# Kernel optimization log

Hardware: AMD Instinct MI355X
Metric: run time of the kernel (lower is better)

The kernel has to match this reference:

```python
import jax, jax.numpy as jnp
from jax import lax

D_MODEL = 1024
BATCH = 2
SEQ = 8192
DEPTH = 2

GRID_W = 64
CTX_LEN = 256
HEAD_DIM = 64
N_HEADS_A = 8
N_KV_A = 2
N_HEADS_B = 8
N_HEADS_C = 8
N_KV_C = 2
MIX_WIDTH = HEAD_DIM * (N_HEADS_A + N_HEADS_B + N_HEADS_C)
Q_BLOCK = 128
NB_ROWS = 8
NB_COLS = 16
WINDOW = 128
ROPE_THETA = 10000.0
EPS = 1e-6
IN_SIZES = (
    N_HEADS_A * HEAD_DIM, N_KV_A * HEAD_DIM, N_KV_A * HEAD_DIM,
    N_HEADS_B * HEAD_DIM, N_HEADS_B * HEAD_DIM, N_HEADS_B * HEAD_DIM,
    N_HEADS_C * HEAD_DIM, N_KV_C * HEAD_DIM, N_KV_C * HEAD_DIM,
    MIX_WIDTH,
)
IN_WIDTH = sum(IN_SIZES)


def rmsnorm(x, w):
    xf = x.astype(jnp.float32)
    y = xf * lax.rsqrt(jnp.mean(xf * xf, axis=-1, keepdims=True) + EPS)
    return y.astype(x.dtype) * w


def softmax_f32(s, dtype):
    return jax.nn.softmax(s.astype(jnp.float32), axis=-1).astype(dtype)


def heads(z, h):
    return z.reshape(z.shape[:-1] + (h, HEAD_DIM))


def split_cols(z):
    outs, off = [], 0
    for sz in IN_SIZES:
        outs.append(z[..., off:off + sz])
        off += sz
    return outs


def axial_rope(n, dtype):
    t = jnp.arange(n, dtype=jnp.int32)
    rows = (t // GRID_W).astype(jnp.float32)
    cols = (t % GRID_W).astype(jnp.float32)
    n_freq = HEAD_DIM // 4
    freq = ROPE_THETA ** (-jnp.arange(n_freq, dtype=jnp.float32) / n_freq)
    ang = jnp.concatenate([rows[:, None] * freq, cols[:, None] * freq], axis=-1)
    return jnp.cos(ang).astype(dtype), jnp.sin(ang).astype(dtype)


def apply_rope(x, cos, sin):
    x1, x2 = jnp.split(x, 2, axis=-1)
    c = cos[None, :, None, :]
    s = sin[None, :, None, :]
    return jnp.concatenate([x1 * c - x2 * s, x1 * s + x2 * c], axis=-1)


def global_gqa(q, k, v, qc, kc, vc, cos, sin, qn, kn, need_ctx):
    B, N = q.shape[0], q.shape[1]
    C = qc.shape[1]
    G = N_HEADS_A // N_KV_A
    scale = HEAD_DIM ** -0.5
    q = apply_rope(rmsnorm(heads(q, N_HEADS_A), qn), cos, sin) * scale
    k = apply_rope(rmsnorm(heads(k, N_KV_A), kn), cos, sin)
    v = heads(v, N_KV_A)
    qc = rmsnorm(heads(qc, N_HEADS_A), qn) * scale
    kc = rmsnorm(heads(kc, N_KV_A), kn)
    vc = heads(vc, N_KV_A)
    k_all = jnp.concatenate([k, kc], axis=1)
    v_all = jnp.concatenate([v, vc], axis=1)
    nblk = N // Q_BLOCK
    qb = q.reshape(B, nblk, Q_BLOCK, N_KV_A, G, HEAD_DIM).transpose(1, 0, 2, 3, 4, 5)

    def block(qi):
        s = jnp.einsum('bqhgd,bkhd->bhgqk', qi, k_all)
        p = softmax_f32(s, v_all.dtype)
        return jnp.einsum('bhgqk,bkhd->bqhgd', p, v_all)

    y = lax.map(block, qb).transpose(1, 0, 2, 3, 4, 5).reshape(B, N, N_HEADS_A * HEAD_DIM)
    yc = None
    if need_ctx:
        qcg = qc.reshape(B, C, N_KV_A, G, HEAD_DIM)
        p = softmax_f32(jnp.einsum('bqhgd,bkhd->bhgqk', qcg, kc), vc.dtype)
        yc = jnp.einsum('bhgqk,bkhd->bqhgd', p, vc).reshape(B, C, N_HEADS_A * HEAD_DIM)
    return y, yc


def neighbourhood_attn(q, k, v, qc, kc, vc, rpb, need_ctx):
    B, N = q.shape[0], q.shape[1]
    C = qc.shape[1]
    H = N_HEADS_B
    scale = HEAD_DIM ** -0.5
    rows = N // GRID_W
    kh = min(NB_ROWS, rows)
    kw = NB_COLS
    t = jnp.arange(N, dtype=jnp.int32)
    r = t // GRID_W
    col = t % GRID_W
    rs = jnp.clip(r - kh // 2, 0, rows - kh)
    cs = jnp.clip(col - kw // 2, 0, GRID_W - kw)
    key_r = rs[:, None, None] + jnp.arange(kh, dtype=jnp.int32)[None, :, None]
    key_c = cs[:, None, None] + jnp.arange(kw, dtype=jnp.int32)[None, None, :]
    idx = (key_r * GRID_W + key_c).reshape(N, kh * kw)
    rel = ((key_r - r[:, None, None] + NB_ROWS - 1) * (2 * NB_COLS - 1)
           + (key_c - col[:, None, None] + NB_COLS - 1)).reshape(N, kh * kw)
    rpb_flat = rpb.reshape(H, -1)
    q = heads(q, H) * scale
    k = heads(k, H)
    v = heads(v, H)
    qc = heads(qc, H) * scale
    kc = heads(kc, H)
    vc = heads(vc, H)
    nblk = N // Q_BLOCK
    kn = kh * kw
    xs = (q.reshape(B, nblk, Q_BLOCK, H, HEAD_DIM).transpose(1, 0, 2, 3, 4),
          idx.reshape(nblk, Q_BLOCK, kn), rel.reshape(nblk, Q_BLOCK, kn))

    def block(args):
        qi, ii, ri = args
        kg = jnp.take(k, ii, axis=1)
        vg = jnp.take(v, ii, axis=1)
        s_nb = jnp.einsum('bqhd,bqkhd->bhqk', qi, kg) + jnp.take(rpb_flat, ri, axis=1)[None]
        s_ctx = jnp.einsum('bqhd,bchd->bhqc', qi, kc)
        p = softmax_f32(jnp.concatenate([s_nb, s_ctx], axis=-1), v.dtype)
        return (jnp.einsum('bhqk,bqkhd->bqhd', p[..., :kn], vg)
                + jnp.einsum('bhqc,bchd->bqhd', p[..., kn:], vc))

    y = lax.map(block, xs).transpose(1, 0, 2, 3, 4).reshape(B, N, H * HEAD_DIM)
    yc = None
    if need_ctx:
        p = softmax_f32(jnp.einsum('bqhd,bchd->bhqc', qc, kc), vc.dtype)
        yc = jnp.einsum('bhqc,bchd->bqhd', p, vc).reshape(B, C, H * HEAD_DIM)
    return y, yc


def window_gqa(q, k, v, qc, kc, vc, cos, sin, sink, need_ctx):
    B, N = q.shape[0], q.shape[1]
    C = qc.shape[1]
    G = N_HEADS_C // N_KV_C
    scale = HEAD_DIM ** -0.5
    q = (apply_rope(heads(q, N_HEADS_C), cos, sin) * scale).reshape(B, N, N_KV_C, G, HEAD_DIM)
    k = apply_rope(heads(k, N_KV_C), cos, sin)
    v = heads(v, N_KV_C)
    qc = (heads(qc, N_HEADS_C) * scale).reshape(B, C, N_KV_C, G, HEAD_DIM)
    kc = heads(kc, N_KV_C)
    vc = heads(vc, N_KV_C)
    pad = ((0, 0), (WINDOW, WINDOW), (0, 0), (0, 0))
    kp = jnp.pad(k, pad)
    vp = jnp.pad(v, pad)
    span = Q_BLOCK + 2 * WINDOW
    sink_l = sink.astype(jnp.float32).reshape(N_KV_C, G)
    neg = jnp.finfo(jnp.float32).min
    nblk = N // Q_BLOCK
    qs = q.reshape(B, nblk, Q_BLOCK, N_KV_C, G, HEAD_DIM).transpose(1, 0, 2, 3, 4, 5)

    def block(args):
        i, qi = args
        start = i * Q_BLOCK
        kb = lax.dynamic_slice_in_dim(kp, start, span, axis=1)
        vb = lax.dynamic_slice_in_dim(vp, start, span, axis=1)
        qpos = start + jnp.arange(Q_BLOCK, dtype=jnp.int32)
        kpos = start - WINDOW + jnp.arange(span, dtype=jnp.int32)
        valid = (jnp.abs(qpos[:, None] - kpos[None, :]) <= WINDOW) & (kpos >= 0)[None, :] & (kpos < N)[None, :]
        s = jnp.where(valid, jnp.einsum('bqhgd,bkhd->bhgqk', qi, kb).astype(jnp.float32), neg)
        s_ctx = jnp.einsum('bqhgd,bkhd->bhgqk', qi, kc).astype(jnp.float32)
        s_sink = jnp.broadcast_to(sink_l[None, :, :, None, None], s.shape[:-1] + (1,))
        p = softmax_f32(jnp.concatenate([s, s_ctx, s_sink], axis=-1), v.dtype)
        return (jnp.einsum('bhgqk,bkhd->bqhgd', p[..., :span], vb)
                + jnp.einsum('bhgqk,bkhd->bqhgd', p[..., span:span + C], vc))

    y = lax.map(block, (jnp.arange(nblk, dtype=jnp.int32), qs))
    y = y.transpose(1, 0, 2, 3, 4, 5).reshape(B, N, N_HEADS_C * HEAD_DIM)
    yc = None
    if need_ctx:
        s = jnp.einsum('bqhgd,bkhd->bhgqk', qc, kc).astype(jnp.float32)
        s_sink = jnp.broadcast_to(sink_l[None, :, :, None, None], s.shape[:-1] + (1,))
        p = softmax_f32(jnp.concatenate([s, s_sink], axis=-1), vc.dtype)
        yc = jnp.einsum('bhgqk,bkhd->bqhgd', p[..., :C], vc).reshape(B, C, N_HEADS_C * HEAD_DIM)
    return y, yc


def layer(x, cx, c_silu, cctx_silu, norm_w, ada_w, ada_b, w_in, w_out, qn, kn, rpb, sink, cos, sin, need_ctx):
    mod = c_silu @ ada_w + ada_b
    mod_c = cctx_silu @ ada_w + ada_b
    shift, scale, gate = jnp.split(mod, 3, axis=-1)
    shift_c, scale_c, gate_c = jnp.split(mod_c, 3, axis=-1)
    hx = rmsnorm(x, norm_w) * (1 + scale[:, None, :]) + shift[:, None, :]
    hc = rmsnorm(cx, norm_w) * (1 + scale_c) + shift_c
    px = split_cols(hx @ w_in)
    pc = split_cols(hc @ w_in)
    ya, yca = global_gqa(px[0], px[1], px[2], pc[0], pc[1], pc[2], cos, sin, qn, kn, need_ctx)
    yb, ycb = neighbourhood_attn(px[3], px[4], px[5], pc[3], pc[4], pc[5], rpb, need_ctx)
    yc_, ycc = window_gqa(px[6], px[7], px[8], pc[6], pc[7], pc[8], cos, sin, sink, need_ctx)
    ux = jnp.concatenate([ya, yb, yc_], axis=-1) * jax.nn.silu(px[9])
    x = x + gate[:, None, :] * (ux @ w_out)
    if need_ctx:
        uc = jnp.concatenate([yca, ycb, ycc], axis=-1) * jax.nn.silu(pc[9])
        cx = cx + gate_c * (uc @ w_out)
    return x, cx


def setup_inputs(seed: int = 0) -> dict:
    key = jax.random.key(seed)
    ks = jax.random.split(key, 14)
    f32 = jnp.float32
    n_rel = (2 * NB_ROWS - 1, 2 * NB_COLS - 1)
    return {
        "x": jax.random.normal(ks[0], (BATCH, SEQ, D_MODEL), f32),
        "c": jax.random.normal(ks[1], (BATCH, D_MODEL), f32),
        "ctx": jax.random.normal(ks[2], (BATCH, CTX_LEN, D_MODEL), f32),
        "c_ctx": jax.random.normal(ks[3], (D_MODEL,), f32),
        "norm_w": 1.0 + 0.05 * jax.random.normal(ks[4], (DEPTH, D_MODEL), f32),
        "ada_w": jax.random.normal(ks[5], (DEPTH, D_MODEL, 3 * D_MODEL), f32) * D_MODEL ** -0.5,
        "ada_b": 0.02 * jax.random.normal(ks[6], (DEPTH, 3 * D_MODEL), f32),
        "w_in": jax.random.normal(ks[7], (DEPTH, D_MODEL, IN_WIDTH), f32) * D_MODEL ** -0.5,
        "w_out": jax.random.normal(ks[8], (DEPTH, MIX_WIDTH, D_MODEL), f32) * MIX_WIDTH ** -0.5,
        "q_norm_a": 1.0 + 0.05 * jax.random.normal(ks[9], (DEPTH, HEAD_DIM), f32),
        "k_norm_a": 1.0 + 0.05 * jax.random.normal(ks[10], (DEPTH, HEAD_DIM), f32),
        "rpb_b": 0.1 * jax.random.normal(ks[11], (DEPTH, N_HEADS_B) + n_rel, f32),
        "sink_c": 0.5 * jax.random.normal(ks[12], (DEPTH, N_HEADS_C), f32),
        "final_norm_w": 1.0 + 0.05 * jax.random.normal(ks[13], (D_MODEL,), f32),
    }


def reference(x, c, ctx, c_ctx, norm_w, ada_w, ada_b, w_in, w_out, q_norm_a, k_norm_a, rpb_b, sink_c, final_norm_w):
    n_tok = x.shape[1]
    cos, sin = axial_rope(n_tok, x.dtype)
    c_silu = jax.nn.silu(c)
    cctx_silu = jax.nn.silu(c_ctx)
    cx = ctx
    for l in range(DEPTH):
        x, cx = layer(x, cx, c_silu, cctx_silu, norm_w[l], ada_w[l], ada_b[l], w_in[l], w_out[l],
                      q_norm_a[l], k_norm_a[l], rpb_b[l], sink_c[l], cos, sin, l < DEPTH - 1)
    return rmsnorm(x, final_norm_w)
```

## Files before the change

### kernel.hip

```cpp
#include <hip/hip_runtime.h>
#include <cstdint>
#include <cstdio>

typedef unsigned short bf16_t;
typedef short bf16x8 __attribute__((ext_vector_type(8)));
typedef float f32x4 __attribute__((ext_vector_type(4)));
typedef unsigned u32x4 __attribute__((ext_vector_type(4)));
#define GAS __attribute__((address_space(1)))
#define LAS __attribute__((address_space(3)))

constexpr int DM = 1024, NB = 2, SEQ = 8192, CTX = 256;
constexpr int ML = NB * SEQ;
constexpr int MT = ML + NB * CTX;
constexpr int NIN = 4608, MIX = 1536;
constexpr int C_QA = 0, C_KA = 512, C_VA = 640, C_QB = 768, C_KB = 1280, C_VB = 1792, C_QC = 2304, C_KC = 2816, C_VC = 2944, C_G = 3072;
constexpr float LOG2E = 1.4426950408889634f;
constexpr float QSCALE = 0.125f * LOG2E;
constexpr float EPS = 1e-6f;
constexpr int NWAVES = 8, NTHREADS = 512;
#ifndef MK_PER_PHASE
#define MK_PER_PHASE 0
#endif
#ifndef PROBE_REP
#define PROBE_REP 0
#endif
constexpr int NPHASES = 10;

constexpr size_t MiB = 1u << 20;
constexpr size_t WS_CTL = 0, CTL_ZERO_BYTES = 1 * MiB;
constexpr size_t WS_MOD = 65536;
constexpr size_t WS_TAB = 1 * MiB;
constexpr size_t WS_WTIN = 4 * MiB;
constexpr size_t WS_WTOUT = 22 * MiB;
constexpr size_t WS_XCTX = 28 * MiB;
constexpr size_t WS_HXU = 32 * MiB;
constexpr size_t WS_P = 82 * MiB;
constexpr size_t WS_END = WS_P + (size_t)MT * NIN * 2;
static_assert(WS_END <= 256 * MiB, "ws map");
constexpr int CW_BAR = 4096;
constexpr int RING_BYTES = 131072, LDSCTL_OFF = RING_BYTES, MISC_OFF = LDSCTL_OFF + 320, LDS_BYTES = 147456;

__device__ __forceinline__ unsigned f2bf(float f) { unsigned u = __builtin_bit_cast(unsigned, f); return (u + 0x7fffu + ((u >> 16) & 1u)) >> 16; }
__device__ __forceinline__ float bf2f(unsigned h) { return __builtin_bit_cast(float, h << 16); }
__device__ __forceinline__ unsigned pk2(float lo, float hi) { return f2bf(lo) | (f2bf(hi) << 16); }
__device__ __forceinline__ float silu_f(float v) { return v / (1.f + __expf(-v)); }
template <int M> __device__ __forceinline__ float swz_xor(float v) { return __builtin_bit_cast(float, __builtin_amdgcn_ds_swizzle(__builtin_bit_cast(int, v), (M << 10) | 0x1f)); }
__device__ __forceinline__ void swap32(float v, float& lo, float& hi) { float a = v, b = v; asm volatile("s_nop 1\n\tv_permlane32_swap_b32 %0, %1" : "+v"(a), "+v"(b)); lo = a; hi = b; }
__device__ __forceinline__ float half_sum(float v) { float a, b; swap32(v, a, b); return a + b; }
__device__ __forceinline__ float half_max(float v) { float a, b; swap32(v, a, b); return fmaxf(a, b); }
__device__ __forceinline__ float wave_sum(float v) {
    v += swz_xor<1>(v); v += swz_xor<2>(v); v += swz_xor<4>(v); v += swz_xor<8>(v); v += swz_xor<16>(v);
    return half_sum(v);
}
__device__ __forceinline__ float wave_max(float v) {
    v = fmaxf(v, swz_xor<1>(v)); v = fmaxf(v, swz_xor<2>(v)); v = fmaxf(v, swz_xor<4>(v)); v = fmaxf(v, swz_xor<8>(v)); v = fmaxf(v, swz_xor<16>(v));
    return half_max(v);
}
#define LDS_WAIT() asm volatile("s_waitcnt lgkmcnt(0)" ::: "memory")
__device__ __forceinline__ int lane_id_fresh() { int l; asm volatile("v_mbcnt_lo_u32_b32 %0, -1, 0\n\tv_mbcnt_hi_u32_b32 %0, -1, %0" : "=v"(l)); return l; }

#define XB_TMO      128
#define XB_XCNT(j)  (256  + 64 * (j))
#define XB_XSUB(j)  (1280 + 64 * (j))
#define XB_XGEN(j)  (2304 + 64 * (j))
#define XB_TOP      3328
#define XB_TOPGEN   3392
#define XCD_BAR_WORDS 3456
#define XB_SPIN_CAP (1u << 18)
__device__ __forceinline__ unsigned xb_ld(unsigned* p)              { return __hip_atomic_load(p, __ATOMIC_RELAXED, __HIP_MEMORY_SCOPE_AGENT); }
__device__ __forceinline__ unsigned xb_add(unsigned* p, unsigned v) { return __hip_atomic_fetch_add(p, v, __ATOMIC_RELAXED, __HIP_MEMORY_SCOPE_AGENT); }
// ... 42 lines not shown
        } else {
            XB_SPIN(xb_ld(&bar[XB_XGEN(b.x)]) == gen, bar);
            __builtin_amdgcn_fence(__ATOMIC_ACQUIRE, "agent");
            asm volatile("s_waitcnt vmcnt(0)" ::: "memory");
        }
    }
    __syncthreads();
}

namespace pg8 {
#define PG8_LAS __attribute__((address_space(3)))
typedef unsigned short bf16_t;
typedef short bf16x8 __attribute__((ext_vector_type(8)));
typedef float f32x4 __attribute__((ext_vector_type(4)));
typedef unsigned u32x4 __attribute__((ext_vector_type(4)));
constexpr int BM = 256, BK = 64, HALF = 128, HTB = HALF * BK * 2  , STAGE_BYTES = 8 * HTB, NXCD = 8, WGM = 8;

__host__ __device__ __forceinline__ int lds_byte(int r, int c) { const int st = (r >> 4) * 2 + (c >> 5), rr = r & 15, cc = c & 31, ob = rr * 64 + cc * 2; return st * 1024 + (ob ^ (((ob >> 9) & 1) << 5)); }
__host__ __device__ __forceinline__ void stage_rc(int b, int& R, int& C) { const int st = b / 1024, sb = b % 1024, swz = sb ^ (((sb >> 9) & 1) << 5); R = (st >> 1) * 16 + swz / 64; C = (st & 1) * 32 + (swz % 64) / 2; }
__host__ __device__ __forceinline__ int perm32(int rho) { const int n = rho >> 4, i = rho & 15; return 8 * (i >> 2) + 4 * n + (i & 3); }

struct Unit { int pm, pn; };
struct Gemm { const bf16_t* A; const bf16_t* Bt; int M, N, K; };

struct StaticOrder {
    int nM, nN, nwg, G, c;
    __host__ __device__ void init(int M, int N, int G_, int c_) { nM = M / BM; nN = N / BM; nwg = nM * nN; G = G_; c = c_; }
    __host__ __device__ bool next(int i, Unit& u) const {
        const long L = (long)i * G + c; if (L >= nwg) return false;
        int wgid = (int)L; { const int q = nwg / NXCD, r = nwg % NXCD, xcd = wgid % NXCD, off = wgid / NXCD; wgid = (xcd < r ? xcd * (q + 1) : r * (q + 1) + (xcd - r) * q) + off; }
        const int nig = WGM * nN, gid = wgid / nig, fm = gid * WGM, gsz = (nM - fm) < WGM ? (nM - fm) : WGM;
        u.pm = fm + ((wgid % nig) % gsz); u.pn = (wgid % nig) / gsz; return true;
    }
    __device__ __forceinline__ void a_ready(const Unit&) const {}
    __device__ __forceinline__ void done(const Unit&) const {}
};
__device__ __forceinline__ unsigned cvt_pk_bf16(float lo, float hi) { unsigned r; asm volatile("v_cvt_pk_bf16_f32 %0, %1, %2" : "=v"(r) : "v"(lo), "v"(hi)); return r; }
typedef float f32x2 __attribute__((ext_vector_type(2)));
struct EpiIn {
    static constexpr bool PERM = true, AFTER_DRAIN = false;
    bf16_t* P; const float* qn; const float* kn; const float* tab;
    __device__ __forceinline__ void operator()(const f32x4 (&acc)[2][2][4][2], const Unit& u, int wr, int wc, int fr, int fq) const {
        const int col0 = u.pn * BM + wc * 64;
        int kind;
        if (col0 < 512) kind = 1; else if (col0 < 640) kind = 2; else if (col0 < 768) kind = 0; else if (col0 < 1280) kind = 3; else if (col0 < 2304) kind = 0;
        else if (col0 < 2816) kind = 4; else if (col0 < 2944) kind = 5; else if (col0 < 3072) kind = 0; else kind = 6;
        kind = __builtin_amdgcn_readfirstlane(kind);
        const bool latent = u.pm < 64;
        const bool do_norm = kind == 1 || kind == 2, do_rope = (kind == 1 || kind == 2 || kind == 4 || kind == 5) && latent, do_scale = kind == 1 || kind == 3 || kind == 4;
        f32x4 wlo[2], whi[2];
        if (do_norm) { const float* w = kind == 1 ? qn : kn;
#pragma unroll
            for (int n = 0; n < 2; ++n) { wlo[n] = *(const f32x4*)(w + 8 * fq + 4 * n); whi[n] = *(const f32x4*)(w + 32 + 8 * fq + 4 * n); } }
#pragma unroll
        for (int ai = 0; ai < 2; ++ai)
#pragma unroll
            for (int m = 0; m < 4; ++m) {
                const int row = u.pm * BM + ai * HALF + wr * 64 + m * 16 + fr;
                f32x4 lo[2], hi[2];
#pragma unroll
                for (int n = 0; n < 2; ++n) { lo[n] = acc[ai][0][m][n]; hi[n] = acc[ai][1][m][n]; }
                if (do_norm) {
                    float ss = 0.f;
#pragma unroll
                    for (int n = 0; n < 2; ++n)
#pragma unroll
                        for (int j = 0; j < 4; ++j) ss += lo[n][j] * lo[n][j] + hi[n][j] * hi[n][j];
                    ss += swz_xor<16>(ss); ss = half_sum(ss);
                    const float rstd = rsqrtf(ss * (1.f / 64.f) + 1e-6f);
#pragma unroll
                    for (int n = 0; n < 2; ++n) { lo[n] = lo[n] * rstd * wlo[n]; hi[n] = hi[n] * rstd * whi[n]; }
                }
                if (do_rope) {
                    const int pr = (4 * u.pm + 2 * ai + wr) & 127, pc = 16 * m + fr;
                    const int pos = fq < 2 ? pr : pc;
                    const float* tp = tab + (pos * 16 + 8 * (fq & 1)) * 2;
#pragma unroll
                    for (int n = 0; n < 2; ++n) {
                        const f32x4 t0 = *(const f32x4*)(tp + 8 * n), t1 = *(const f32x4*)(tp + 8 * n + 4);
                        const float cs[4] = {t0[0], t0[2], t1[0], t1[2]}, sn[4] = {t0[1], t0[3], t1[1], t1[3]};
#pragma unroll
                        for (int j = 0; j < 4; ++j) { const float a = lo[n][j], b = hi[n][j]; lo[n][j] = a * cs[j] - b * sn[j]; hi[n][j] = a * sn[j] + b * cs[j]; }
                    }
                }
                if (do_scale) {
#pragma unroll
                    for (int n = 0; n < 2; ++n) { lo[n] = lo[n] * (0.125f * 1.4426950408889634f); hi[n] = hi[n] * (0.125f * 1.4426950408889634f); }
                }
                if (kind == 6) {
#pragma unroll
                    for (int n = 0; n < 2; ++n)
#pragma unroll
                        for (int j = 0; j < 4; ++j) { lo[n][j] = lo[n][j] / (1.f + __expf(-lo[n][j])); hi[n][j] = hi[n][j] / (1.f + __expf(-hi[n][j])); }
                }
                bf16_t* rowp = P + (size_t)row * 4608 + col0 + 8 * fq;
                u32x4 w0, w1;
                w0.x = cvt_pk_bf16(lo[0][0], lo[0][1]); w0.y = cvt_pk_bf16(lo[0][2], lo[0][3]); w0.z = cvt_pk_bf16(lo[1][0], lo[1][1]); w0.w = cvt_pk_bf16(lo[1][2], lo[1][3]);
                w1.x = cvt_pk_bf16(hi[0][0], hi[0][1]); w1.y = cvt_pk_bf16(hi[0][2], hi[0][3]); w1.z = cvt_pk_bf16(hi[1][0], hi[1][1]); w1.w = cvt_pk_bf16(hi[1][2], hi[1][3]);
                *(u32x4*)rowp = w0; *(u32x4*)(rowp + 32) = w1;
            }
    }
};
struct EpiOut {
    static constexpr bool PERM = false, AFTER_DRAIN = false;
    const float* mod; const float* xlat_in; const float* xctx_in; float* xlat_out; float* xctx_out;
    __device__ __forceinline__ void operator()(const f32x4 (&acc)[2][2][4][2], const Unit& u, int wr, int wc, int fr, int fq) const {
        const bool latent = u.pm < 64;
        const int v = latent ? (u.pm >> 5) : 2;
        const float* gate = mod + (size_t)v * 3072 + 2048;
        const float* xin = latent ? xlat_in : xctx_in - (size_t)16384 * 1024;
        float* xout = latent ? xlat_out : xctx_out - (size_t)16384 * 1024;
        const int col0 = u.pn * BM + wc * 32 + 4 * fq;
        f32x4 g[2][2];
#pragma unroll
        for (int bj = 0; bj < 2; ++bj)
#pragma unroll
            for (int n = 0; n < 2; ++n) g[bj][n] = *(const f32x4*)(gate + col0 + bj * HALF + n * 16);
#pragma unroll
        for (int ai = 0; ai < 2; ++ai)
#pragma unroll
            for (int m = 0; m < 4; ++m) { const size_t off = (size_t)(u.pm * BM + ai * HALF + wr * 64 + m * 16 + fr) * 1024 + col0;
#pragma unroll
                for (int bj = 0; bj < 2; ++bj)
#pragma unroll
                    for (int n = 0; n < 2; ++n) { const f32x4 xo = *(const f32x4*)(xin + off + bj * HALF + n * 16); *(f32x4*)(xout + off + bj * HALF + n * 16) = xo + g[bj][n] * acc[ai][bj][m][n]; }
            }
    }
};
template <class Epi, class Sched, bool ALIGN_EPI = false, bool SP2 = false>
__device__ __forceinline__ void gemm_phase(PG8_LAS unsigned char* lds, const Gemm g, const Sched& S, const Epi& E, const int wid  ) {
    int lane; asm volatile("v_mbcnt_lo_u32_b32 %0, -1, 0\n\tv_mbcnt_hi_u32_b32 %0, -1, %0" : "=v"(lane));
    const int tid = wid * 64 + lane, wr = wid >> 2, wc = wid & 3, fr = lane & 15, fq = lane >> 4;
    const int K = g.K, nt = K / BK;
    unsigned voffA[2], voffB[2];
#pragma unroll
    for (int i = 0; i < 2; ++i) { int R, C; stage_rc(tid * 16 + i * 8192, R, C); const int Rb = Epi::PERM ? ((R & ~31) + perm32(R & 31)) : R;
        voffA[i] = (unsigned)(R * K + C) * 2u; voffB[i] = (unsigned)(Rb * K + C) * 2u; }
    const size_t kstep = (size_t)(BK * 2);
    const size_t hstep = (size_t)HALF * K * 2;
    const size_t tstep = 2 * hstep;
    const unsigned ldsw = (unsigned)wid * 1024u;
    const int aoff = lds_byte(wr * 64 + fr, fq * 8), boff = lds_byte(wc * 32 + fr, fq * 8);
#define PG8_SA(b, h) (((b) * 2 + (h)) * HTB)
#define PG8_SB(b, h) ((4 + (b) * 2 + (h)) * HTB)
#define PG8_STAGE(bufoff, gbase, voff) do { _Pragma("unroll") for (int _i = 0; _i < 2; ++_i) \
        __builtin_amdgcn_global_load_lds((const unsigned*)((const char*)(gbase) + (voff)[_i]), (PG8_LAS unsigned*)(lds + (bufoff) + ldsw + _i * 8192), 16, 0, 0); } while (0)
#define PG8_LDA(dst, b, h) do { _Pragma("unroll") for (int m = 0; m < 4; ++m) _Pragma("unroll") for (int k = 0; k < 2; ++k) dst[m][k] = *(const PG8_LAS bf16x8*)(lds + PG8_SA(b, h) + aoff + m * 2048 + k * 1024); } while (0)
#define PG8_LDB(dst, b, h) do { _Pragma("unroll") for (int n = 0; n < 2; ++n) _Pragma("unroll") for (int k = 0; k < 2; ++k) dst[n][k] = *(const PG8_LAS bf16x8*)(lds + PG8_SB(b, h) + boff + n * 2048 + k * 1024); } while (0)
#define PG8_MMA(ai, bj, At, Bt) do { __builtin_amdgcn_s_setprio(1); _Pragma("unroll") for (int m = 0; m < 4; ++m) _Pragma("unroll") for (int n = 0; n < 2; ++n) _Pragma("unroll") for (int k = 0; k < 2; ++k) \
        acc[ai][bj][m][n] = __builtin_amdgcn_mfma_f32_16x16x32_bf16(Bt[n][k], At[m][k], acc[ai][bj][m][n], 0, 0, 0); __builtin_amdgcn_s_setprio(0); } while (0)
#define PG8_WAIT_V(n) asm volatile("s_waitcnt vmcnt(" #n ")" ::: "memory")
#define PG8_WAIT_L(n) asm volatile("s_waitcnt lgkmcnt(" #n ")" ::: "memory")
#define PG8_BAR __builtin_amdgcn_s_barrier()
#define PG8_SCHED __builtin_amdgcn_sched_barrier(0)
    Unit cur, nxt; int ui = 0;
    if (!S.next(0, cur)) return;
    f32x4 acc[2][2][4][2];
#pragma unroll
// ... 29 lines not shown
            const char* a2 = last ? nA : cA + (size_t)(t + 2) * kstep; const char* b2 = last ? nB : cB + (size_t)(t + 2) * kstep;
            const char* a3 = a2 + kstep; const char* b3 = b2 + kstep;
            if (last && has_next) S.a_ready(nxt);
            if constexpr (SP2) {
            PG8_LDB(B0, 0, 0); PG8_LDB(B1, 0, 1); PG8_SCHED; PG8_LDA(At, 0, 0); PG8_STAGE(PG8_SA(1, 1), a1 + hstep, voffA);
            PG8_WAIT_V(8); PG8_WAIT_L(0); PG8_BAR; PG8_MMA(0, 0, At, B0); PG8_MMA(0, 1, At, B1); PG8_BAR; PG8_SCHED;
            PG8_LDA(At, 0, 1); PG8_STAGE(PG8_SB(0, 0), b2, voffB); PG8_STAGE(PG8_SB(0, 1), b2 + hstep, voffB); PG8_STAGE(PG8_SA(0, 0), a2, voffA);
            PG8_WAIT_V(8); PG8_WAIT_L(0); PG8_BAR; PG8_MMA(1, 0, At, B0); PG8_MMA(1, 1, At, B1); PG8_BAR; PG8_SCHED;
            PG8_LDB(B0, 1, 0); PG8_LDB(B1, 1, 1); PG8_SCHED; PG8_LDA(At, 1, 0); PG8_STAGE(PG8_SA(0, 1), a2 + hstep, voffA);
            PG8_WAIT_V(8); PG8_WAIT_L(0); PG8_BAR; PG8_MMA(0, 0, At, B0); PG8_MMA(0, 1, At, B1); PG8_BAR; PG8_SCHED;
            PG8_LDA(At, 1, 1); PG8_STAGE(PG8_SB(1, 0), b3, voffB); PG8_STAGE(PG8_SB(1, 1), b3 + hstep, voffB); PG8_STAGE(PG8_SA(1, 0), a3, voffA);
            PG8_WAIT_V(8); PG8_WAIT_L(0); PG8_BAR; PG8_MMA(1, 0, At, B0); PG8_MMA(1, 1, At, B1); PG8_BAR; PG8_SCHED;
            } else {
            PG8_LDB(B0, 0, 0); PG8_SCHED; PG8_LDA(At, 0, 0); PG8_STAGE(PG8_SA(1, 1), a1 + hstep, voffA);
            PG8_WAIT_L(8); PG8_BAR; PG8_WAIT_L(0); PG8_MMA(0, 0, At, B0); PG8_BAR; PG8_SCHED;
            PG8_LDB(B1, 0, 1); PG8_STAGE(PG8_SB(0, 0), b2, voffB);
            PG8_BAR; PG8_WAIT_L(0); PG8_MMA(0, 1, At, B1); PG8_BAR;
            PG8_LDA(At, 0, 1); PG8_STAGE(PG8_SA(0, 0), a2, voffA);
            PG8_BAR; PG8_WAIT_L(0); PG8_MMA(1, 0, At, B0); PG8_BAR; PG8_SCHED;
            PG8_STAGE(PG8_SB(0, 1), b2 + hstep, voffB);
            PG8_WAIT_V(6); PG8_BAR; PG8_MMA(1, 1, At, B1); PG8_BAR;
            PG8_LDB(B0, 1, 0); PG8_SCHED; PG8_LDA(At, 1, 0); PG8_STAGE(PG8_SA(0, 1), a2 + hstep, voffA);
            PG8_WAIT_L(8); PG8_BAR; PG8_WAIT_L(0); PG8_MMA(0, 0, At, B0); PG8_BAR; PG8_SCHED;
            PG8_LDB(B1, 1, 1); PG8_STAGE(PG8_SB(1, 0), b3, voffB);
            PG8_BAR; PG8_WAIT_L(0); PG8_MMA(0, 1, At, B1); PG8_BAR;
            PG8_LDA(At, 1, 1); PG8_STAGE(PG8_SA(1, 0), a3, voffA);
            PG8_BAR; PG8_WAIT_L(0); PG8_MMA(1, 0, At, B0); PG8_BAR; PG8_SCHED;
            PG8_STAGE(PG8_SB(1, 1), b3 + hstep, voffB);
            PG8_WAIT_V(6); PG8_BAR; PG8_MMA(1, 1, At, B1); PG8_BAR;
            }
        }
        if constexpr (ALIGN_EPI) { if (wr == 0) PG8_BAR; }
        if constexpr (!Epi::AFTER_DRAIN) { E(acc, cur, wr, wc, fr, fq); S.done(cur); }
        if (!has_next) break;
#pragma unroll
        for (int a = 0; a < 2; ++a)
#pragma unroll
            for (int b = 0; b < 2; ++b)
#pragma unroll
                for (int m = 0; m < 4; ++m)
#pragma unroll
                    for (int n = 0; n < 2; ++n) acc[a][b][m][n] = (f32x4){0.f, 0.f, 0.f, 0.f};
        cur = nxt; cA = nA; cB = nB; ++ui;
        if constexpr (ALIGN_EPI) { if (wr == 1) PG8_BAR; }
    }
    PG8_WAIT_V(0);
    if constexpr (!ALIGN_EPI) { if (wr == 0) PG8_BAR; }
    PG8_BAR;
    if constexpr (Epi::AFTER_DRAIN) { E.fused(acc, cur, wr, wc, fr, fq, lds, wid, lane); S.done(cur); }
#undef PG8_SA
#undef PG8_SB
#undef PG8_STAGE
#undef PG8_LDA
#undef PG8_LDB
#undef PG8_MMA
#undef PG8_WAIT_V
#undef PG8_WAIT_L
#undef PG8_BAR
#undef PG8_SCHED
}
}

struct Ctx {
    LAS unsigned char* lds; int tid, lane, wave, vcu, G;
};
__device__ __forceinline__ Ctx fresh(const Ctx& F0) { Ctx F = F0; const int l = lane_id_fresh(); F.lane = l; F.tid = F0.wave * 64 + l; return F; }

// ... 351 lines not shown
}
__device__ __forceinline__ Unit get_unit(int vv,int i){ if(i<2) return unit_A(2*vv+i); if(i<4){ Unit u=unit_B(2*vv+i-2); u.bias_build=(i==2)?1:0; return u; } if(i<6) return unit_C(2*vv+i-4); return unit_ctx(vv); }
__device__ __forceinline__ void attn_phase(int vcu,int G,const bf16*P,bf16*U,const float*rpbl,const float*sinkl,const float*qnl,const float*knl,bool need_ctx,char*lds,const int wid){
  bool nomaxA; { const int l=lane_id_fresh(); float a=fabsf(qnl[l]),b=fabsf(knl[l]);
    a=wave_max(a); b=wave_max(b);
    nomaxA=__builtin_amdgcn_readfirstlane((int)(11.6f*a*b<80.f))!=0;
    float*tt=(float*)(lds+LDS_T); { const int i=wid*64+l; if(i<128){ const int x=i-48; tt[i]=(x>=0&&x<16)?0.f:-INFINITY; } }
    __syncthreads(); }
  int ring=0; bool pre=false;
  for(int vv=vcu;vv<256;vv+=G){
    const int n=6+((need_ctx&&vv<48)?1:0);
    for(int i=0;i<n;++i){
      const Unit cur=get_unit(vv,i); const bool has_nx=i+1<n; const Unit nx=get_unit(vv,has_nx?i+1:i);
      run_unit(cur,nx,has_nx,pre,ring,P,U,rpbl,sinkl,lds,wid,nomaxA); pre=has_nx; } }
}
#undef SBAR
#undef WAIT_BAR
}

__device__ __forceinline__ void phase_final_norm(const Ctx& F0, float* x, const float* w) {
    const Ctx F = fresh(F0);
    const int gw = F.vcu * NWAVES + F.wave, NGW = F.G * NWAVES, lane = F.lane;
    for (int row = gw; row < ML; row += NGW) {
        float* xr = x + (size_t)row * DM;
        f32x4 xv[4]; float ss = 0.f;
#pragma unroll
        for (int j = 0; j < 4; ++j) { xv[j] = *(const f32x4*)(xr + 256 * j + 4 * lane); ss += xv[j][0] * xv[j][0] + xv[j][1] * xv[j][1] + xv[j][2] * xv[j][2] + xv[j][3] * xv[j][3]; }
        const float rstd = rsqrtf(wave_sum(ss) * (1.f / DM) + EPS);
#pragma unroll
        for (int j = 0; j < 4; ++j) { const f32x4 wv = *(const f32x4*)(w + 256 * j + 4 * lane); f32x4 y = xv[j] * rstd * wv; *(f32x4*)(xr + 256 * j + 4 * lane) = y; }
    }
}

__device__ __forceinline__ void ctx_out_proj(const Ctx& F0, const bf16_t* U, const bf16_t* WT, const float* mod, const float* xctx_in, float* xctx_out) {
    const Ctx F = fresh(F0);
    const int lane = F.lane, fr = lane & 15, fq = lane >> 4, w = F.wave;
    LAS float* red = (LAS float*)F.lds;
    for (int it = F.vcu; it < 256; it += F.G) {
        const int row0 = ML + (it >> 4) * 32, col0 = (it & 15) * 64;
        f32x4 acc[2][4];
#pragma unroll
        for (int m = 0; m < 2; ++m)
#pragma unroll
            for (int n = 0; n < 4; ++n) acc[m][n] = (f32x4){0.f, 0.f, 0.f, 0.f};
        const bf16_t* ap = U + (size_t)(row0 + fr) * MIX + w * 192 + 8 * fq;
        const bf16_t* bp = WT + (size_t)(col0 + fr) * MIX + w * 192 + 8 * fq;
#pragma unroll
        for (int k0 = 0; k0 < 192; k0 += 32) {
            bf16x8 a[2], b[4];
#pragma unroll
            for (int m = 0; m < 2; ++m) a[m] = *(const bf16x8*)(ap + (size_t)(16 * m) * MIX + k0);
#pragma unroll
            for (int n = 0; n < 4; ++n) b[n] = *(const bf16x8*)(bp + (size_t)(16 * n) * MIX + k0);
#pragma unroll
            for (int m = 0; m < 2; ++m)
#pragma unroll
                for (int n = 0; n < 4; ++n) acc[m][n] = __builtin_amdgcn_mfma_f32_16x16x32_bf16(a[m], b[n], acc[m][n], 0, 0, 0);
        }
#pragma unroll
        for (int m = 0; m < 2; ++m)
#pragma unroll
            for (int n = 0; n < 4; ++n)
#pragma unroll
                for (int r = 0; r < 4; ++r) red[(w * 32 + 16 * m + 4 * fq + r) * 64 + 16 * n + fr] = acc[m][n][r];
        __syncthreads();
        const float* gate = mod + 2 * 3072 + 2048;
#pragma unroll
        for (int j = 0; j < 4; ++j) {
            const int idx = F.tid + 512 * j, row = idx >> 6, col = idx & 63;
            float s = 0.f;
#pragma unroll
            for (int ww = 0; ww < 8; ++ww) s += red[(ww * 32 + row) * 64 + col];
            const size_t o = (size_t)(row0 - ML + row) * DM + col0 + col;
            xctx_out[o] = xctx_in[o] + gate[col0 + col] * s;
        }
        __syncthreads();
    }
}

struct Args { const float* in[14]; float* out; unsigned char* ws; int ph_lo, ph_hi; };
__global__ void __launch_bounds__(NTHREADS, 2) fwd_kernel(Args args) {
    extern __shared__ __attribute__((aligned(16))) unsigned char lds[];
    Ctx F;
    F.lds = (LAS unsigned char*)lds;
    F.wave = __builtin_amdgcn_readfirstlane((int)threadIdx.x >> 6); F.lane = lane_id_fresh(); F.tid = F.wave * 64 + F.lane;
    F.G = gridDim.x; { const int bx = blockIdx.x; F.vcu = (F.G % 8 == 0) ? (bx % 8) * (F.G / 8) + bx / 8 : bx; }
    volatile LAS unsigned* MISC = (volatile LAS unsigned*)(F.lds + MISC_OFF);
    for (int u = F.tid; u < (LDS_BYTES - LDSCTL_OFF) / 4; u += NTHREADS) ((LAS unsigned*)(F.lds + LDSCTL_OFF))[u] = 0u;
    __syncthreads();
    unsigned char* ws = args.ws;
    unsigned* ctl = (unsigned*)(ws + WS_CTL);
    XcdBarrier bar; bar.bar = ctl + CW_BAR; bar.x = 0; bar.st = nullptr;
    if (!MK_PER_PHASE) bar = xcd_barrier_post(ctl + CW_BAR, MISC + 8);
    const float* x = args.in[0]; const float* c = args.in[1]; const float* ctxin = args.in[2]; const float* c_ctx = args.in[3];
    const float* norm_w = args.in[4]; const float* ada_w = args.in[5]; const float* ada_b = args.in[6];
    const float* w_in = args.in[7]; const float* w_out = args.in[8]; const float* qn = args.in[9]; const float* kn = args.in[10];
    const float* rpb = args.in[11]; const float* sink = args.in[12]; const float* fnw = args.in[13];
    float* out = args.out;
    float* tab = (float*)(ws + WS_TAB); float* mod = (float*)(ws + WS_MOD);
    bf16_t* wtin = (bf16_t*)(ws + WS_WTIN); bf16_t* wtout = (bf16_t*)(ws + WS_WTOUT); float* xctx = (float*)(ws + WS_XCTX);
    bf16_t* HX = (bf16_t*)(ws + WS_HXU); bf16_t* U = (bf16_t*)(ws + WS_HXU); bf16_t* P = (bf16_t*)(ws + WS_P);
    const int lo = args.ph_lo, hi = args.ph_hi;
#define IN(k) (lo <= (k) && (k) < hi)
#define SEAM(k) do { if (IN(k) && IN((k) + 1)) xcd_barrier(bar, F.wave); } while (0)
    if (IN(0)) { phase_prologue(F, w_in, w_out, c, c_ctx, ada_w, ada_b, wtin, wtout, tab, mod); }
    SEAM(0);
#pragma unroll 1
    for (int l = 0; l < 2; ++l) {
        const float* xl = l == 0 ? x : out; const float* xc = l == 0 ? ctxin : xctx;
        const float* modl = mod + (size_t)l * 3 * 3072;
        const int pb = 1 + 4 * l;
        if (IN(pb)) { phase_norm_mod(F, xl, xc, norm_w + l * DM, modl, HX); if (PROBE_REP & 4) phase_norm_mod(F, xl, xc, norm_w + l * DM, modl, HX); }
        SEAM(pb);
        if (IN(pb + 1)) { pg8::Gemm g{HX, wtin + (size_t)l * NIN * DM, MT, NIN, DM}; pg8::StaticOrder S; S.init(MT, NIN, F.G, (int)blockIdx.x);
            pg8::EpiIn E{P, qn + l * 64, kn + l * 64, tab};
            pg8::gemm_phase<pg8::EpiIn, pg8::StaticOrder, true, true>(F.lds, g, S, E, F.wave);
            if (PROBE_REP & 2) pg8::gemm_phase<pg8::EpiIn, pg8::StaticOrder, true, true>(F.lds, g, S, E, F.wave); }
        SEAM(pb + 1);
        if (IN(pb + 2)) { att::attn_phase(F.vcu, F.G, P, U, rpb + (size_t)l * 8 * 465, sink + l * 8, qn + l * 64, kn + l * 64, l == 0, (char*)lds, F.wave);
            if (PROBE_REP & 1) att::attn_phase(F.vcu, F.G, P, U, rpb + (size_t)l * 8 * 465, sink + l * 8, qn + l * 64, kn + l * 64, l == 0, (char*)lds, F.wave); }
        SEAM(pb + 2);
        if (IN(pb + 3)) { if (l == 0) ctx_out_proj(F, U, wtout, modl, xc, xctx);
            const int mrows = ML; pg8::Gemm g{U, wtout + (size_t)l * DM * MIX, mrows, DM, MIX}; pg8::StaticOrder S; S.init(mrows, DM, F.G, (int)blockIdx.x);
            pg8::EpiOut E{modl, xl, xc, out, xctx};
            pg8::gemm_phase<pg8::EpiOut, pg8::StaticOrder, true, true>(F.lds, g, S, E, F.wave);
            if ((PROBE_REP & 8) && l == 0) pg8::gemm_phase<pg8::EpiOut, pg8::StaticOrder, true, true>(F.lds, g, S, E, F.wave); }
        SEAM(pb + 3);
    }
    if (IN(9)) phase_final_norm(F, out, fnw);
#undef IN
#undef SEAM
}

extern "C" void kernel_launch(void* const* d_in, const int* in_sizes, int n_in, void* d_out, int out_size, void* d_ws, size_t ws_size, hipStream_t stream) {
    static int grid = 0;
    if (grid == 0) {
        int dev = 0, cus = 0, per_cu = 0;
        if (n_in != 14 || ws_size < WS_END) { fprintf(stderr, "kernel_launch: unexpected inputs / workspace\n"); grid = -1; return; }
        if (hipGetDevice(&dev) != hipSuccess || hipDeviceGetAttribute(&cus, hipDeviceAttributeMultiprocessorCount, dev) != hipSuccess) { grid = -1; return; }
        if (hipFuncSetAttribute((const void*)fwd_kernel, hipFuncAttributeMaxDynamicSharedMemorySize, LDS_BYTES) != hipSuccess) { fprintf(stderr, "kernel_launch: hipFuncSetAttribute failed\n"); grid = -1; return; }
        if (hipOccupancyMaxActiveBlocksPerMultiprocessor(&per_cu, (const void*)fwd_kernel, NTHREADS, LDS_BYTES) != hipSuccess || per_cu < 1) { fprintf(stderr, "kernel_launch: occupancy query says %d\n", per_cu); }
        (void)hipGetLastError();
        grid = cus;
    }
    if (grid < 0) return;
    (void)hipMemsetAsync((char*)d_ws + WS_CTL, 0, CTL_ZERO_BYTES, stream);
    Args a{};
    for (int i = 0; i < 14; ++i) a.in[i] = (const float*)d_in[i];
    a.out = (float*)d_out; a.ws = (unsigned char*)d_ws;
#if MK_PER_PHASE
    for (int p = 0; p < NPHASES; ++p) { a.ph_lo = p; a.ph_hi = p + 1; hipLaunchKernelGGL(fwd_kernel, dim3(grid), dim3(NTHREADS), LDS_BYTES, stream, a); }
#else
    a.ph_lo = 0; a.ph_hi = NPHASES;
    hipLaunchKernelGGL(fwd_kernel, dim3(grid), dim3(NTHREADS), LDS_BYTES, stream, a);
#endif
}
```

Measured before the change: 1.308 ms.

## Fuse layer-1 norm/modulation into layer-0 output-projection epilogue with deferred rstd

Removes the layer-1 norm/modulation phase and its grid barrier. The layer-0 output-projection epilogue now writes the bf16 normalised-and-scaled activations directly and accumulates per-row sum of squares with atomics. The shift term is folded into a precomputed per-variant column bias (shift times W_in), and rstd is applied in the input-GEMM epilogue. The kernel also reads args through the kernarg pointer to cut register pressure and drops the per-phase launch path. The cost is atomics, extra epilogue work, and different rounding because rstd is applied after the bf16 GEMM.

```diff
diff --git a/kernel.hip b/kernel.hip
--- a/kernel.hip
+++ b/kernel.hip
@@ -24,18 +24,21 @@
 #ifndef PROBE_REP
 #define PROBE_REP 0
 #endif
-constexpr int NPHASES = 10;
+constexpr int NPHASES = 9;
 
 constexpr size_t MiB = 1u << 20;
 constexpr size_t WS_CTL = 0, CTL_ZERO_BYTES = 1 * MiB;
 constexpr size_t WS_MOD = 65536;
-constexpr size_t WS_TAB = 1 * MiB;
-constexpr size_t WS_WTIN = 4 * MiB;
-constexpr size_t WS_WTOUT = 22 * MiB;
-constexpr size_t WS_XCTX = 28 * MiB;
-constexpr size_t WS_HXU = 32 * MiB;
-constexpr size_t WS_P = 82 * MiB;
+constexpr size_t WS_SS = 262144;
+constexpr size_t WS_TAB = 524288;
+constexpr size_t WS_SW = 589824;
+constexpr size_t WS_WTIN = 1 * MiB;
+constexpr size_t WS_WTOUT = 19 * MiB;
+constexpr size_t WS_HX = 25 * MiB;
+constexpr size_t WS_U = 58 * MiB;
+constexpr size_t WS_P = WS_U + (size_t)MT * MIX * 2;
 constexpr size_t WS_END = WS_P + (size_t)MT * NIN * 2;
+static_assert(WS_SW + 3 * 4608 * 4 <= CTL_ZERO_BYTES && WS_SS + MT * 4 <= WS_TAB && WS_HX + (size_t)MT * DM * 2 <= WS_U, "ws map");
 static_assert(WS_END <= 256 * MiB, "ws map");
 constexpr int CW_BAR = 4096;
 constexpr int RING_BYTES = 131072, LDSCTL_OFF = RING_BYTES, MISC_OFF = LDSCTL_OFF + 320, LDS_BYTES = 147456;
@@ -144,6 +147,7 @@
         const int nig = WGM * nN, gid = wgid / nig, fm = gid * WGM, gsz = (nM - fm) < WGM ? (nM - fm) : WGM;
         u.pm = fm + ((wgid % nig) % gsz); u.pn = (wgid % nig) / gsz; return true;
     }
+    __device__ __forceinline__ bool has(int i) const { return (long)i * G + c < nwg; }
     __device__ __forceinline__ void a_ready(const Unit&) const {}
     __device__ __forceinline__ void done(const Unit&) const {}
 };
@@ -152,8 +156,15 @@
 struct EpiIn {
     static constexpr bool PERM = true, AFTER_DRAIN = false;
     bf16_t* P; const float* qn; const float* kn; const float* tab;
+    const float* ss; const float* sw; int defer;
     __device__ __forceinline__ void operator()(const f32x4 (&acc)[2][2][4][2], const Unit& u, int wr, int wc, int fr, int fq) const {
         const int col0 = u.pn * BM + wc * 64;
+        f32x4 cl[2][2];
+        if (defer) { const float* swv = sw + (size_t)(u.pm < 64 ? (u.pm >> 5) : 2) * 4608 + col0 + 8 * fq;
+#pragma unroll
+            for (int bj = 0; bj < 2; ++bj)
+#pragma unroll
+                for (int n = 0; n < 2; ++n) cl[bj][n] = *(const f32x4*)(swv + 32 * bj + 4 * n); }
         int kind;
         if (col0 < 512) kind = 1; else if (col0 < 640) kind = 2; else if (col0 < 768) kind = 0; else if (col0 < 1280) kind = 3; else if (col0 < 2304) kind = 0;
         else if (col0 < 2816) kind = 4; else if (col0 < 2944) kind = 5; else if (col0 < 3072) kind = 0; else kind = 6;
@@ -172,6 +183,9 @@
                 f32x4 lo[2], hi[2];
 #pragma unroll
                 for (int n = 0; n < 2; ++n) { lo[n] = acc[ai][0][m][n]; hi[n] = acc[ai][1][m][n]; }
+                if (defer) { const float rs = rsqrtf(ss[row] * (1.f / 1024.f) + 1e-6f);
+#pragma unroll
+                    for (int n = 0; n < 2; ++n) { lo[n] = lo[n] * rs + cl[0][n]; hi[n] = hi[n] * rs + cl[1][n]; } }
                 if (do_norm) {
                     float ss = 0.f;
 #pragma unroll
@@ -215,27 +229,30 @@
 };
 struct EpiOut {
     static constexpr bool PERM = false, AFTER_DRAIN = false;
-    const float* mod; const float* xlat_in; const float* xctx_in; float* xlat_out; float* xctx_out;
+    const float* mod; const float* xin; float* xout; int emit; const float* nw_next; const float* mod_next; bf16_t* An; float* ss;
     __device__ __forceinline__ void operator()(const f32x4 (&acc)[2][2][4][2], const Unit& u, int wr, int wc, int fr, int fq) const {
-        const bool latent = u.pm < 64;
-        const int v = latent ? (u.pm >> 5) : 2;
+        const int v = u.pm >> 5;
         const float* gate = mod + (size_t)v * 3072 + 2048;
-        const float* xin = latent ? xlat_in : xctx_in - (size_t)16384 * 1024;
-        float* xout = latent ? xlat_out : xctx_out - (size_t)16384 * 1024;
         const int col0 = u.pn * BM + wc * 32 + 4 * fq;
-        f32x4 g[2][2];
+        f32x4 g[2][2], gn[2][2];
 #pragma unroll
         for (int bj = 0; bj < 2; ++bj)
 #pragma unroll
-            for (int n = 0; n < 2; ++n) g[bj][n] = *(const f32x4*)(gate + col0 + bj * HALF + n * 16);
+            for (int n = 0; n < 2; ++n) { g[bj][n] = *(const f32x4*)(gate + col0 + bj * HALF + n * 16);
+                if (emit) gn[bj][n] = *(const f32x4*)(nw_next + col0 + bj * HALF + n * 16) * (*(const f32x4*)(mod_next + (size_t)v * 3072 + 1024 + col0 + bj * HALF + n * 16) + 1.0f); }
 #pragma unroll
         for (int ai = 0; ai < 2; ++ai)
 #pragma unroll
-            for (int m = 0; m < 4; ++m) { const size_t off = (size_t)(u.pm * BM + ai * HALF + wr * 64 + m * 16 + fr) * 1024 + col0;
+            for (int m = 0; m < 4; ++m) { const int row = u.pm * BM + ai * HALF + wr * 64 + m * 16 + fr; const size_t off = (size_t)row * 1024 + col0;
+                float sq = 0.f;
 #pragma unroll
                 for (int bj = 0; bj < 2; ++bj)
 #pragma unroll
-                    for (int n = 0; n < 2; ++n) { const f32x4 xo = *(const f32x4*)(xin + off + bj * HALF + n * 16); *(f32x4*)(xout + off + bj * HALF + n * 16) = xo + g[bj][n] * acc[ai][bj][m][n]; }
+                    for (int n = 0; n < 2; ++n) { const f32x4 xo = *(const f32x4*)(xin + off + bj * HALF + n * 16); const f32x4 xn = xo + g[bj][n] * acc[ai][bj][m][n];
+                        *(f32x4*)(xout + off + bj * HALF + n * 16) = xn;
+                        if (emit) { sq += (xn[0] * xn[0] + xn[1] * xn[1]) + (xn[2] * xn[2] + xn[3] * xn[3]); const f32x4 a = xn * gn[bj][n];
+                            uint2 w; w.x = cvt_pk_bf16(a[0], a[1]); w.y = cvt_pk_bf16(a[2], a[3]); *(uint2*)(An + off + bj * HALF + n * 16) = w; } }
+                if (emit) { sq += swz_xor<16>(sq); sq = half_sum(sq); if (fq == 0) atomicAdd(ss + row, sq); }
             }
     }
 };
@@ -331,7 +348,7 @@
         }
         if constexpr (ALIGN_EPI) { if (wr == 0) PG8_BAR; }
         if constexpr (!Epi::AFTER_DRAIN) { E(acc, cur, wr, wc, fr, fq); S.done(cur); }
-        if (!has_next) break;
+        if (!S.has(ui + 1)) break;
 #pragma unroll
         for (int a = 0; a < 2; ++a)
 #pragma unroll
@@ -749,7 +766,7 @@
     }
 }
 
-__device__ __forceinline__ void ctx_out_proj(const Ctx& F0, const bf16_t* U, const bf16_t* WT, const float* mod, const float* xctx_in, float* xctx_out) {
+__device__ __forceinline__ void ctx_out_proj(const Ctx& F0, const bf16_t* U, const bf16_t* WT, const float* mod, const float* xctx_in, const float* nw_next, const float* mod_next, bf16_t* An, float* ss) {
     const Ctx F = fresh(F0);
     const int lane = F.lane, fr = lane & 15, fq = lane >> 4, w = F.wave;
     LAS float* red = (LAS float*)F.lds;
@@ -782,21 +799,48 @@
                 for (int r = 0; r < 4; ++r) red[(w * 32 + 16 * m + 4 * fq + r) * 64 + 16 * n + fr] = acc[m][n][r];
         __syncthreads();
         const float* gate = mod + 2 * 3072 + 2048;
+        const int col = col0 + lane;
+        const float gnc = nw_next[col] * (1.f + mod_next[2 * 3072 + 1024 + col]);
 #pragma unroll
         for (int j = 0; j < 4; ++j) {
-            const int idx = F.tid + 512 * j, row = idx >> 6, col = idx & 63;
+            const int row = w + 8 * j;
             float s = 0.f;
 #pragma unroll
-            for (int ww = 0; ww < 8; ++ww) s += red[(ww * 32 + row) * 64 + col];
-            const size_t o = (size_t)(row0 - ML + row) * DM + col0 + col;
-            xctx_out[o] = xctx_in[o] + gate[col0 + col] * s;
+            for (int ww = 0; ww < 8; ++ww) s += red[(ww * 32 + row) * 64 + lane];
+            const size_t o = (size_t)(row0 - ML + row) * DM + col;
+            const float xn = xctx_in[o] + gate[col] * s;
+            An[(size_t)(row0 + row) * DM + col] = (bf16_t)f2bf(xn * gnc);
+            const float sq = wave_sum(xn * xn);
+            if (lane == 0) atomicAdd(ss + row0 + row, sq);
         }
         __syncthreads();
     }
 }
 
+__device__ __forceinline__ void phase_shift_w(const Ctx& F0, const bf16_t* WT, const float* mod_next, float* sw) {
+    const Ctx F = fresh(F0);
+    const int gw = F.vcu * NWAVES + F.wave, NGW = F.G * NWAVES, lane = F.lane;
+    for (int p = gw; p < NIN; p += NGW) {
+        const int ncol = (p & ~255) + 64 * ((p >> 5) & 3) + 32 * ((p >> 7) & 1) + (p & 31);
+        const u32x4 w0 = *(const u32x4*)(WT + (size_t)p * DM + 16 * lane), w1 = *(const u32x4*)(WT + (size_t)p * DM + 16 * lane + 8);
+        float wf[16];
+        wf[0] = bf2f(w0.x & 0xffffu); wf[1] = bf2f(w0.x >> 16); wf[2] = bf2f(w0.y & 0xffffu); wf[3] = bf2f(w0.y >> 16); wf[4] = bf2f(w0.z & 0xffffu); wf[5] = bf2f(w0.z >> 16); wf[6] = bf2f(w0.w & 0xffffu); wf[7] = bf2f(w0.w >> 16);
+        wf[8] = bf2f(w1.x & 0xffffu); wf[9] = bf2f(w1.x >> 16); wf[10] = bf2f(w1.y & 0xffffu); wf[11] = bf2f(w1.y >> 16); wf[12] = bf2f(w1.z & 0xffffu); wf[13] = bf2f(w1.z >> 16); wf[14] = bf2f(w1.w & 0xffffu); wf[15] = bf2f(w1.w >> 16);
+#pragma unroll
+        for (int v = 0; v < 3; ++v) {
+            const float* sh = mod_next + (size_t)v * 3072 + 16 * lane; float s = 0.f;
+#pragma unroll
+            for (int q = 0; q < 4; ++q) { const f32x4 t = *(const f32x4*)(sh + 4 * q); s += t[0] * wf[4 * q] + t[1] * wf[4 * q + 1] + t[2] * wf[4 * q + 2] + t[3] * wf[4 * q + 3]; }
+            s = wave_sum(s);
+            if (lane == 0) sw[v * NIN + ncol] = s;
+        }
+    }
+}
+
 struct Args { const float* in[14]; float* out; unsigned char* ws; int ph_lo, ph_hi; };
-__global__ void __launch_bounds__(NTHREADS, 2) fwd_kernel(Args args) {
+typedef const Args __attribute__((address_space(4))) * KArgs;
+__device__ __forceinline__ KArgs kargs() { KArgs p = (KArgs)__builtin_amdgcn_kernarg_segment_ptr(); asm volatile("" : "+s"(p)); return p; }
+__global__ void __launch_bounds__(NTHREADS, 2) fwd_kernel(Args args_unused) {
     extern __shared__ __attribute__((aligned(16))) unsigned char lds[];
     Ctx F;
     F.lds = (LAS unsigned char*)lds;
@@ -805,48 +849,35 @@
     volatile LAS unsigned* MISC = (volatile LAS unsigned*)(F.lds + MISC_OFF);
     for (int u = F.tid; u < (LDS_BYTES - LDSCTL_OFF) / 4; u += NTHREADS) ((LAS unsigned*)(F.lds + LDSCTL_OFF))[u] = 0u;
     __syncthreads();
-    unsigned char* ws = args.ws;
-    unsigned* ctl = (unsigned*)(ws + WS_CTL);
-    XcdBarrier bar; bar.bar = ctl + CW_BAR; bar.x = 0; bar.st = nullptr;
-    if (!MK_PER_PHASE) bar = xcd_barrier_post(ctl + CW_BAR, MISC + 8);
-    const float* x = args.in[0]; const float* c = args.in[1]; const float* ctxin = args.in[2]; const float* c_ctx = args.in[3];
-    const float* norm_w = args.in[4]; const float* ada_w = args.in[5]; const float* ada_b = args.in[6];
-    const float* w_in = args.in[7]; const float* w_out = args.in[8]; const float* qn = args.in[9]; const float* kn = args.in[10];
-    const float* rpb = args.in[11]; const float* sink = args.in[12]; const float* fnw = args.in[13];
-    float* out = args.out;
-    float* tab = (float*)(ws + WS_TAB); float* mod = (float*)(ws + WS_MOD);
-    bf16_t* wtin = (bf16_t*)(ws + WS_WTIN); bf16_t* wtout = (bf16_t*)(ws + WS_WTOUT); float* xctx = (float*)(ws + WS_XCTX);
-    bf16_t* HX = (bf16_t*)(ws + WS_HXU); bf16_t* U = (bf16_t*)(ws + WS_HXU); bf16_t* P = (bf16_t*)(ws + WS_P);
-    const int lo = args.ph_lo, hi = args.ph_hi;
-#define IN(k) (lo <= (k) && (k) < hi)
-#define SEAM(k) do { if (IN(k) && IN((k) + 1)) xcd_barrier(bar, F.wave); } while (0)
-    if (IN(0)) { phase_prologue(F, w_in, w_out, c, c_ctx, ada_w, ada_b, wtin, wtout, tab, mod); }
-    SEAM(0);
-#pragma unroll 1
+    XcdBarrier bar;
+    { KArgs A = kargs(); bar = xcd_barrier_post((unsigned*)(A->ws + WS_CTL) + CW_BAR, MISC + 8); }
+#define SEAM() do { KArgs A_ = kargs(); bar.bar = (unsigned*)(A_->ws + WS_CTL) + CW_BAR; xcd_barrier(bar, F.wave); } while (0)
+#define WSP(T, off) ((T*)(A->ws + (off)))
+    { KArgs A = kargs(); phase_prologue(F, A->in[7], A->in[8], A->in[1], A->in[3], A->in[5], A->in[6], WSP(bf16_t, WS_WTIN), WSP(bf16_t, WS_WTOUT), WSP(float, WS_TAB), WSP(float, WS_MOD)); }
+    SEAM();
+    { KArgs A = kargs(); phase_norm_mod(F, A->in[0], A->in[2], A->in[4], WSP(float, WS_MOD), WSP(bf16_t, WS_HX));
+      phase_shift_w(F, WSP(bf16_t, WS_WTIN) + (size_t)NIN * DM, WSP(float, WS_MOD) + 3 * 3072, WSP(float, WS_SW)); }
+    SEAM();
+#pragma unroll
     for (int l = 0; l < 2; ++l) {
-        const float* xl = l == 0 ? x : out; const float* xc = l == 0 ? ctxin : xctx;
-        const float* modl = mod + (size_t)l * 3 * 3072;
-        const int pb = 1 + 4 * l;
-        if (IN(pb)) { phase_norm_mod(F, xl, xc, norm_w + l * DM, modl, HX); if (PROBE_REP & 4) phase_norm_mod(F, xl, xc, norm_w + l * DM, modl, HX); }
-        SEAM(pb);
-        if (IN(pb + 1)) { pg8::Gemm g{HX, wtin + (size_t)l * NIN * DM, MT, NIN, DM}; pg8::StaticOrder S; S.init(MT, NIN, F.G, (int)blockIdx.x);
-            pg8::EpiIn E{P, qn + l * 64, kn + l * 64, tab};
+        { KArgs A = kargs(); pg8::Gemm g{WSP(bf16_t, WS_HX), WSP(bf16_t, WS_WTIN) + (size_t)l * NIN * DM, MT, NIN, DM}; pg8::StaticOrder S; S.init(MT, NIN, F.G, (int)blockIdx.x);
+            pg8::EpiIn E{WSP(bf16_t, WS_P), A->in[9] + l * 64, A->in[10] + l * 64, WSP(float, WS_TAB), WSP(float, WS_SS), WSP(float, WS_SW), l};
             pg8::gemm_phase<pg8::EpiIn, pg8::StaticOrder, true, true>(F.lds, g, S, E, F.wave);
             if (PROBE_REP & 2) pg8::gemm_phase<pg8::EpiIn, pg8::StaticOrder, true, true>(F.lds, g, S, E, F.wave); }
-        SEAM(pb + 1);
-        if (IN(pb + 2)) { att::attn_phase(F.vcu, F.G, P, U, rpb + (size_t)l * 8 * 465, sink + l * 8, qn + l * 64, kn + l * 64, l == 0, (char*)lds, F.wave);
-            if (PROBE_REP & 1) att::attn_phase(F.vcu, F.G, P, U, rpb + (size_t)l * 8 * 465, sink + l * 8, qn + l * 64, kn + l * 64, l == 0, (char*)lds, F.wave); }
-        SEAM(pb + 2);
-        if (IN(pb + 3)) { if (l == 0) ctx_out_proj(F, U, wtout, modl, xc, xctx);
-            const int mrows = ML; pg8::Gemm g{U, wtout + (size_t)l * DM * MIX, mrows, DM, MIX}; pg8::StaticOrder S; S.init(mrows, DM, F.G, (int)blockIdx.x);
-            pg8::EpiOut E{modl, xl, xc, out, xctx};
-            pg8::gemm_phase<pg8::EpiOut, pg8::StaticOrder, true, true>(F.lds, g, S, E, F.wave);
-            if ((PROBE_REP & 8) && l == 0) pg8::gemm_phase<pg8::EpiOut, pg8::StaticOrder, true, true>(F.lds, g, S, E, F.wave); }
-        SEAM(pb + 3);
-    }
-    if (IN(9)) phase_final_norm(F, out, fnw);
-#undef IN
+        SEAM();
+        { KArgs A = kargs(); att::attn_phase(F.vcu, F.G, WSP(bf16_t, WS_P), WSP(bf16_t, WS_U), A->in[11] + (size_t)l * 8 * 465, A->in[12] + l * 8, A->in[9] + l * 64, A->in[10] + l * 64, l == 0, (char*)lds, F.wave);
+            if (PROBE_REP & 1) att::attn_phase(F.vcu, F.G, WSP(bf16_t, WS_P), WSP(bf16_t, WS_U), A->in[11] + (size_t)l * 8 * 465, A->in[12] + l * 8, A->in[9] + l * 64, A->in[10] + l * 64, l == 0, (char*)lds, F.wave); }
+        SEAM();
+        { KArgs A = kargs(); const float* modl = WSP(float, WS_MOD) + (size_t)l * 3 * 3072; const float* xl = l == 0 ? A->in[0] : A->out;
+            if (l == 0) ctx_out_proj(F, WSP(bf16_t, WS_U), WSP(bf16_t, WS_WTOUT), modl, A->in[2], A->in[4] + DM, WSP(float, WS_MOD) + 3 * 3072, WSP(bf16_t, WS_HX), WSP(float, WS_SS));
+            pg8::Gemm g{WSP(bf16_t, WS_U), WSP(bf16_t, WS_WTOUT) + (size_t)l * DM * MIX, ML, DM, MIX}; pg8::StaticOrder S; S.init(ML, DM, F.G, (int)blockIdx.x);
+            pg8::EpiOut E{modl, xl, A->out, l == 0 ? 1 : 0, A->in[4] + DM, WSP(float, WS_MOD) + 3 * 3072, WSP(bf16_t, WS_HX), WSP(float, WS_SS)};
+            pg8::gemm_phase<pg8::EpiOut, pg8::StaticOrder, true, true>(F.lds, g, S, E, F.wave); }
+        SEAM();
+    }
+    { KArgs A = kargs(); phase_final_norm(F, A->out, A->in[13]); }
 #undef SEAM
+#undef WSP
 }
 
 extern "C" void kernel_launch(void* const* d_in, const int* in_sizes, int n_in, void* d_out, int out_size, void* d_ws, size_t ws_size, hipStream_t stream) {
@@ -865,10 +896,6 @@
     Args a{};
     for (int i = 0; i < 14; ++i) a.in[i] = (const float*)d_in[i];
     a.out = (float*)d_out; a.ws = (unsigned char*)d_ws;
-#if MK_PER_PHASE
-    for (int p = 0; p < NPHASES; ++p) { a.ph_lo = p; a.ph_hi = p + 1; hipLaunchKernelGGL(fwd_kernel, dim3(grid), dim3(NTHREADS), LDS_BYTES, stream, a); }
-#else
     a.ph_lo = 0; a.ph_hi = NPHASES;
     hipLaunchKernelGGL(fwd_kernel, dim3(grid), dim3(NTHREADS), LDS_BYTES, stream, a);
-#endif
-}
+}
```

Result: no change. 1.296 ms (-1.0%).
